# Performance work log

Measured on AMD Instinct MI355X. Metric: run time of the kernel, lower is better.

The kernel has to match this reference:

```python
"""One inference step of a hybrid diffusion / flow-matching backbone (4 trunk layers).

Layer pattern: layer i uses token mixer (i mod 2): 0 -> grouped-query attention with per-head
RMS-normalised q/k and 2-D axial rotary positions on latent tokens, swept in 128-query blocks;
1 -> multi-scale pooling mixer (centred windows 2/4/8/16 on four channel groups, minus token,
per-group linear map, per-channel scale). Every layer is followed by a dense SwiGLU FFN.
Every sub-layer: x <- x + gate * RMSNorm_post(mixer(RMSNorm_pre(x) * (1 + scale) + shift)),
with (shift, scale, gate) from SiLU(cond) through a per-layer linear map; cond = c for latents
and the learned constant c_ctx for context tokens.
Context tokens read only context tokens; latent queries attend in one softmax to all latent keys
plus all cached context keys. Pooling treats context and latents as separate sequences.

Inputs:
  x_prompt  (BATCH, SEQ, D_MODEL)             context tokens of new requests (group i)
  x_sample  (DEC_BATCH, DEC_SEQ, D_MODEL)     noisy latent tokens (group ii)
  c         (DEC_BATCH, D_MODEL)              conditioning vectors of group ii
  cache_k   (DEC_BATCH, N_ATTN_LAYERS, PAST_LEN, N_KV_HEADS, HEAD_DIM)  cached context keys
  cache_v   (DEC_BATCH, N_ATTN_LAYERS, PAST_LEN, N_KV_HEADS, HEAD_DIM)  cached context values
  weights (see setup_inputs)
Outputs (tuple):
  y_prompt  (BATCH, SEQ, D_MODEL)
  y_sample  (DEC_BATCH, DEC_SEQ, D_MODEL)
  new_k     (BATCH, N_ATTN_LAYERS, SEQ, N_KV_HEADS, HEAD_DIM)   context keys of group i
  new_v     (BATCH, N_ATTN_LAYERS, SEQ, N_KV_HEADS, HEAD_DIM)   context values of group i
"""
import jax, jax.numpy as jnp
from jax import lax
import numpy as np

D_MODEL = 1024
BATCH = 32
SEQ = 256
DEPTH = 4
DEC_BATCH = 4
DEC_SEQ = 2048
PAST_LEN = 512

GRID_W = 64
N_MIXERS = 2
N_ATTN_LAYERS = (DEPTH + 1) // 2
N_POOL_LAYERS = DEPTH // 2
HEAD_DIM = 128
N_HEADS = D_MODEL // HEAD_DIM
N_KV_HEADS = 2
Q_W = N_HEADS * HEAD_DIM
KV_W = N_KV_HEADS * HEAD_DIM
QKV_W = Q_W + 2 * KV_W
ROPE_PAIRS = HEAD_DIM // 4
ROPE_BASE = 10000.0
Q_BLOCK = 128
POOL_WINDOWS = (2, 4, 8, 16)
N_POOL_GROUPS = len(POOL_WINDOWS)
POOL_DG = D_MODEL // N_POOL_GROUPS
D_FF = ((8 * D_MODEL // 3 + 255) // 256) * 256
N_MOD = 6
EPS = 1e-6


def rmsnorm(x, g):
    xf = x.astype(jnp.float32)
    y = xf * lax.rsqrt(jnp.mean(xf * xf, axis=-1, keepdims=True) + EPS)
    return (y * g.astype(jnp.float32)).astype(x.dtype)


def modulation(cond, w, b):
    ada = jax.nn.silu(cond) @ w + b
    return ada.reshape(cond.shape[0], 1, N_MOD, D_MODEL)


def modulate(h, shift, scale):
    return h * (1.0 + scale) + shift


def project_qkv(h, w_qkv, qk_g):
    B, T, _ = h.shape
    qkv = h @ w_qkv
    q = qkv[..., :Q_W].reshape(B, T, N_HEADS, HEAD_DIM)
    k = qkv[..., Q_W:Q_W + KV_W].reshape(B, T, N_KV_HEADS, HEAD_DIM)
    v = qkv[..., Q_W + KV_W:].reshape(B, T, N_KV_HEADS, HEAD_DIM)
    return rmsnorm(q, qk_g[0]), rmsnorm(k, qk_g[1]), v


def axial_rope(x):
    B, n, H, _ = x.shape
    rows = n // GRID_W
    row = jnp.broadcast_to(jnp.arange(rows)[:, None], (rows, GRID_W)).reshape(n).astype(jnp.float32)
    col = jnp.broadcast_to(jnp.arange(GRID_W)[None, :], (rows, GRID_W)).reshape(n).astype(jnp.float32)
    inv = ROPE_BASE ** (-jnp.arange(ROPE_PAIRS, dtype=jnp.float32) / ROPE_PAIRS)
    ang = jnp.stack([row[:, None] * inv, col[:, None] * inv], axis=1)
    cos = jnp.cos(ang)[None, :, None]
    sin = jnp.sin(ang)[None, :, None]
    xf = x.astype(jnp.float32).reshape(B, n, H, 2, 2, ROPE_PAIRS)
    x1, x2 = xf[..., 0, :], xf[..., 1, :]
    out = jnp.stack([x1 * cos - x2 * sin, x2 * cos + x1 * sin], axis=-2)
    return out.reshape(x.shape).astype(x.dtype)


def block_attention(q, k, v):
    B, Tq, H, Dh = q.shape
    kvh = k.shape[2]
    G = H // kvh
    nb = Tq // Q_BLOCK
    scale = 1.0 / np.sqrt(Dh)
    kf = k.astype(jnp.float32)
    qb = q.reshape(B, nb, Q_BLOCK, kvh, G, Dh).transpose(1, 0, 2, 3, 4, 5)

    def one_block(qblk):
        s = jnp.einsum('bqkgd,bskd->bkgqs', qblk.astype(jnp.float32), kf) * scale
        p = jax.nn.softmax(s, axis=-1).astype(v.dtype)
        return jnp.einsum('bkgqs,bskd->bqkgd', p, v)

    o = lax.map(one_block, qb)
    return o.transpose(1, 0, 2, 3, 4, 5).reshape(B, Tq, H * Dh)


def multiscale_pool(h, w_pool, pool_scale):
    B, T, D = h.shape
    hf = h.astype(jnp.float32)
    cs = jnp.concatenate([jnp.zeros((B, 1, D), jnp.float32), jnp.cumsum(hf, axis=1)], axis=1)
    t = jnp.arange(T)
    outs = []
    for g, w in enumerate(POOL_WINDOWS):
        lo = jnp.clip(t - w // 2, 0, T)
        hi = jnp.clip(t + w - w // 2, 0, T)
        cnt = (hi - lo).astype(jnp.float32)[None, :, None]
        csg = cs[..., g * POOL_DG:(g + 1) * POOL_DG]
        pooled = (csg[:, hi] - csg[:, lo]) / cnt - hf[..., g * POOL_DG:(g + 1) * POOL_DG]
        outs.append(pooled.astype(h.dtype) @ w_pool[g])
    return jnp.concatenate(outs, axis=-1) * pool_scale


def swiglu(h, w_up, w_down):
    gu = h @ w_up
    return (jax.nn.silu(gu[..., :D_FF]) * gu[..., D_FF:]) @ w_down


def setup_inputs(seed: int = 0) -> dict:
    key = jax.random.key(seed)
    ks = jax.random.split(key, 16)
    f32 = jnp.float32
    nrm = lambda k, s: jax.random.normal(k, s, f32)
    return {
        "x_prompt": nrm(ks[0], (BATCH, SEQ, D_MODEL)),
        "x_sample": nrm(ks[1], (DEC_BATCH, DEC_SEQ, D_MODEL)),
        "c": nrm(ks[2], (DEC_BATCH, D_MODEL)),
        "cache_k": nrm(ks[3], (DEC_BATCH, N_ATTN_LAYERS, PAST_LEN, N_KV_HEADS, HEAD_DIM)),
        "cache_v": nrm(ks[4], (DEC_BATCH, N_ATTN_LAYERS, PAST_LEN, N_KV_HEADS, HEAD_DIM)),
        "c_ctx": nrm(ks[5], (D_MODEL,)),
        "w_ada": nrm(ks[6], (DEPTH, D_MODEL, N_MOD * D_MODEL)) * (0.5 * D_MODEL ** -0.5),
        "b_ada": nrm(ks[7], (DEPTH, N_MOD * D_MODEL)) * 0.02,
        "norm_gains": 1.0 + 0.05 * nrm(ks[8], (DEPTH, 4, D_MODEL)),
        "w_qkv": nrm(ks[9], (N_ATTN_LAYERS, D_MODEL, QKV_W)) * D_MODEL ** -0.5,
        "qk_gains": 1.0 + 0.05 * nrm(ks[10], (N_ATTN_LAYERS, 2, HEAD_DIM)),
        "w_o": nrm(ks[11], (N_ATTN_LAYERS, Q_W, D_MODEL)) * Q_W ** -0.5,
        "w_pool": nrm(ks[12], (N_POOL_LAYERS, N_POOL_GROUPS, POOL_DG, POOL_DG)) * POOL_DG ** -0.5,
        "pool_scale": 0.5 + 0.1 * nrm(ks[13], (N_POOL_LAYERS, D_MODEL)),
        "w_up": nrm(ks[14], (DEPTH, D_MODEL, 2 * D_FF)) * D_MODEL ** -0.5,
        "w_down": nrm(ks[15], (DEPTH, D_FF, D_MODEL)) * D_FF ** -0.5,
    }


def reference(x_prompt, x_sample, c, cache_k, cache_v, c_ctx, w_ada, b_ada, norm_gains,
              w_qkv, qk_gains, w_o, w_pool, pool_scale, w_up, w_down):
    xp = x_prompt
    xs = x_sample
    new_ks = []
    new_vs = []
    for layer in range(DEPTH):
        g = norm_gains[layer]
        mp = modulation(c_ctx[None, :], w_ada[layer], b_ada[layer])
        ms = modulation(c, w_ada[layer], b_ada[layer])
        hp = modulate(rmsnorm(xp, g[0]), mp[:, :, 0], mp[:, :, 1])
        hs = modulate(rmsnorm(xs, g[0]), ms[:, :, 0], ms[:, :, 1])
        if layer % N_MIXERS == 0:
            a = layer // N_MIXERS
            qp, kp, vp = project_qkv(hp, w_qkv[a], qk_gains[a])
            op = block_attention(qp, kp, vp) @ w_o[a]
            new_ks.append(kp)
            new_vs.append(vp)
            qs, ks_, vs_ = project_qkv(hs, w_qkv[a], qk_gains[a])
            qs = axial_rope(qs)
            ks_ = axial_rope(ks_)
            k_all = jnp.concatenate([ks_, cache_k[:, a]], axis=1)
            v_all = jnp.concatenate([vs_, cache_v[:, a]], axis=1)
            os_ = block_attention(qs, k_all, v_all) @ w_o[a]
        else:
            p = layer // N_MIXERS
            op = multiscale_pool(hp, w_pool[p], pool_scale[p])
            os_ = multiscale_pool(hs, w_pool[p], pool_scale[p])
        xp = xp + mp[:, :, 2] * rmsnorm(op, g[1])
        xs = xs + ms[:, :, 2] * rmsnorm(os_, g[1])
        hp = modulate(rmsnorm(xp, g[2]), mp[:, :, 3], mp[:, :, 4])
        hs = modulate(rmsnorm(xs, g[2]), ms[:, :, 3], ms[:, :, 4])
        xp = xp + mp[:, :, 5] * rmsnorm(swiglu(hp, w_up[layer], w_down[layer]), g[3])
        xs = xs + ms[:, :, 5] * rmsnorm(swiglu(hs, w_up[layer], w_down[layer]), g[3])
    new_k = jnp.stack(new_ks, axis=1)
    new_v = jnp.stack(new_vs, axis=1)
    return (xp, xs, new_k, new_v)
```

## Files before the change

kernel.hip:

```cpp
#include <hip/hip_runtime.h>
#include <hip/hip_cooperative_groups.h>
#include <hip/hip_bf16.h>
#include <cstdio>
#include <cstdint>
namespace cg = cooperative_groups;

#define LAS __attribute__((address_space(3)))
typedef unsigned short bf16_t;
typedef short bf16x8 __attribute__((ext_vector_type(8)));
typedef short s16x4 __attribute__((ext_vector_type(4)));
typedef float f32x4 __attribute__((ext_vector_type(4)));
typedef float f32x16 __attribute__((ext_vector_type(16)));
typedef unsigned u32x4 __attribute__((ext_vector_type(4)));
typedef unsigned u32x2 __attribute__((ext_vector_type(2)));

constexpr int DM = 1024, NP = 8192, NS = 8192, NTOK = NP + NS, DFF = 2816, QKVW = 1536, NMODW = 6144;
constexpr int SEQ_P = 256, SEQ_S = 2048, PAST = 512, KV_S = SEQ_S + PAST, KVW = 256;
constexpr float EPS = 1e-6f;
constexpr int NWAVES = 8;

constexpr size_t MiB = 1u << 20;
constexpr size_t WS_WQKV = 1 * MiB;
constexpr size_t WS_WO = 7 * MiB;
constexpr size_t WS_WPOOL = 11 * MiB;
constexpr size_t WS_WUP = 12 * MiB;
constexpr size_t WS_WDN = 56 * MiB;
constexpr size_t WS_MOD = 78 * MiB;
constexpr size_t WS_H = 80 * MiB;
constexpr size_t WS_X16 = 112 * MiB;
constexpr size_t X16_COPY = 32 * MiB;
constexpr size_t WS_MIX = 176 * MiB;
constexpr size_t WS_QKV = WS_MIX;
constexpr size_t WS_KP = WS_MIX + 32 * MiB;
constexpr size_t WS_VP = WS_MIX + 36 * MiB;
constexpr size_t WS_ATTO = WS_MIX + 40 * MiB;
constexpr size_t WS_KS = WS_MIX + 72 * MiB;
constexpr size_t WS_VS = WS_MIX + 82 * MiB;
constexpr size_t WS_ACT = WS_MIX + 92 * MiB;
constexpr size_t KVS_LAYER = 5 * MiB;
constexpr size_t WS_END = WS_MIX + 180 * MiB;

constexpr size_t CTL_ZERO_BYTES = 65536; constexpr int CW_BAR = 4096, CW_SEAM = 8192;
constexpr size_t WS_XB1 = 131072, WS_XB2 = 393216;
constexpr size_t WS_RS = 655360;
constexpr int LDS_BYTES = 147456;

struct Params {
    const float *x_prompt, *x_sample, *c, *cache_k, *cache_v, *c_ctx, *w_ada, *b_ada, *norm_gains, *w_qkv, *qk_gains, *w_o, *w_pool, *pool_scale, *w_up, *w_down;
    float* out; unsigned char* ws;
};

typedef const __attribute__((address_space(4))) Params* KParamsPtr;
__device__ __forceinline__ Params kparams() {
    KParamsPtr q = (KParamsPtr)__builtin_amdgcn_kernarg_segment_ptr(); asm volatile("" : "+s"(q));
    Params p;
    p.x_prompt = q->x_prompt; p.x_sample = q->x_sample; p.c = q->c; p.cache_k = q->cache_k; p.cache_v = q->cache_v; p.c_ctx = q->c_ctx; p.w_ada = q->w_ada; p.b_ada = q->b_ada;
    p.norm_gains = q->norm_gains; p.w_qkv = q->w_qkv; p.qk_gains = q->qk_gains; p.w_o = q->w_o; p.w_pool = q->w_pool; p.pool_scale = q->pool_scale; p.w_up = q->w_up; p.w_down = q->w_down;
    p.out = q->out; p.ws = q->ws;
    return p;
}

__device__ __forceinline__ unsigned cvt_pk_bf16(float lo, float hi) { unsigned r; asm volatile("v_cvt_pk_bf16_f32 %0, %1, %2" : "=v"(r) : "v"(lo), "v"(hi)); return r; }
__device__ __forceinline__ float bf_lo(unsigned u) { return __uint_as_float(u << 16); }
__device__ __forceinline__ float bf_hi(unsigned u) { return __uint_as_float(u & 0xffff0000u); }

__device__ __forceinline__ float sum_xor16(float v) { auto r = __builtin_amdgcn_permlane16_swap(__float_as_uint(v), __float_as_uint(v), false, false); return __uint_as_float(r[0]) + __uint_as_float(r[1]); }
__device__ __forceinline__ float sum_xor32(float v) { auto r = __builtin_amdgcn_permlane32_swap(__float_as_uint(v), __float_as_uint(v), false, false); return __uint_as_float(r[0]) + __uint_as_float(r[1]); }
template <int CTRL> __device__ __forceinline__ float dpp_f(float v) { return __uint_as_float((unsigned)__builtin_amdgcn_update_dpp(0, (int)__float_as_uint(v), CTRL, 0xf, 0xf, true)); }
__device__ __forceinline__ float row16_sum(float v) { v += dpp_f<0x128>(v); v += dpp_f<0x124>(v); v += dpp_f<0x122>(v); v += dpp_f<0x121>(v); return v; }
__device__ __forceinline__ float wave_sum(float v) { return sum_xor32(sum_xor16(row16_sum(v))); }
__device__ __forceinline__ int opaque_tid() { int t = threadIdx.x; asm volatile("" : "+v"(t)); return t; }
__device__ __forceinline__ int vcu();
__device__ __forceinline__ float silu_f(float x) { return x / (1.0f + __expf(-x)); }

namespace pg8 {
constexpr int BM = 256, BK = 64, HALF = 128, HTB = HALF * BK * 2, STAGE_BYTES = 8 * HTB, NXCD = 8, WGM = 8;
__host__ __device__ __forceinline__ int lds_byte(int r, int c) { const int st = (r >> 4) * 2 + (c >> 5), rr = r & 15, cc = c & 31, ob = rr * 64 + cc * 2; return st * 1024 + (ob ^ (((ob >> 9) & 1) << 5)); }
__host__ __device__ __forceinline__ void stage_rc(int b, int& R, int& C) { const int st = b / 1024, sb = b % 1024, swz = sb ^ (((sb >> 9) & 1) << 5); R = (st >> 1) * 16 + swz / 64; C = (st & 1) * 32 + (swz % 64) / 2; }
__host__ __device__ __forceinline__ int perm32(int rho) { const int n = rho >> 4, i = rho & 15; return 8 * (i >> 2) + 4 * n + (i & 3); }

struct Unit { int pm, pn; };
struct Gemm { const bf16_t* A; const bf16_t* Bt; int M, N, K; int lda; int acol; };

struct StaticOrder {
    int nM, nN, nwg, G, c;
    __device__ void init(int M, int N, int G_, int c_) { nM = M / BM; nN = N / BM; nwg = nM * nN; G = G_; c = c_; }
    __device__ bool next(int i, Unit& u) const {
        const long L = (long)i * G + c; if (L >= nwg) return false;
        int wgid = (int)L; { const int q = nwg / NXCD, r = nwg % NXCD, xcd = wgid % NXCD, off = wgid / NXCD; wgid = (xcd < r ? xcd * (q + 1) : r * (q + 1) + (xcd - r) * q) + off; }
        const int nig = WGM * nN, gid = wgid / nig, fm = gid * WGM, gsz = (nM - fm) < WGM ? (nM - fm) : WGM;
        u.pm = fm + ((wgid % nig) % gsz); u.pn = (wgid % nig) / gsz; return true;
    }
};

struct EpiBf16 {
    static constexpr bool PERM = true, AFTER_DRAIN = false;
    bf16_t* O; int ldc;
    __device__ __forceinline__ void operator()(const f32x4 (&acc)[2][2][4][2], const Unit& u, int wr, int wc, int fr, int fq, LAS unsigned char* lds) const {
        const int row0 = u.pm * BM + wr * 64 + fr; const int col0 = u.pn * BM + wc * 32 + 8 * fq;
#pragma unroll
        for (int ai = 0; ai < 2; ++ai)
#pragma unroll
            for (int m = 0; m < 4; ++m) { bf16_t* rowp = O + (size_t)(row0 + ai * HALF + m * 16) * ldc + col0;
#pragma unroll
                for (int bj = 0; bj < 2; ++bj) { const f32x4 v0 = acc[ai][bj][m][0], v1 = acc[ai][bj][m][1];
                    u32x4 w; w.x = cvt_pk_bf16(v0[0], v0[1]); w.y = cvt_pk_bf16(v0[2], v0[3]); w.z = cvt_pk_bf16(v1[0], v1[1]); w.w = cvt_pk_bf16(v1[2], v1[3]);
                    *(u32x4*)(rowp + bj * HALF) = w; } }
    }
};

template <int KIND, bool SMP>
__device__ __forceinline__ void qkv_body(const f32x4 (&acc)[2][2][4][2], const LAS float* XS, bf16_t* dst, int dstride, float* onew, int rl0, int ntok0, int a, f32x4 g1, f32x4 g2, f32x4 inv) {
#pragma unroll
    for (int ai = 0; ai < 2; ++ai)
#pragma unroll
        for (int m = 0; m < 4; ++m) { const int rl = ai * HALF + rl0 + m * 16;
            f32x4 cs, sn;
            if (SMP && KIND < 2) { const int ntok = ntok0 + rl; const float pos = (float)(a == 0 ? (ntok >> 6) : (ntok & 63));
#pragma unroll
                for (int j = 0; j < 4; ++j) { const float rev = __builtin_amdgcn_fractf(pos * inv[j]); sn[j] = __builtin_amdgcn_sinf(rev); cs[j] = __builtin_amdgcn_cosf(rev); } }
#pragma unroll
            for (int bj = 0; bj < 2; ++bj) { f32x4 o1 = acc[ai][bj][m][0], o2 = acc[ai][bj][m][1];
                if (KIND < 2) { const f32x4 ps = *(const LAS f32x4*)(XS + (rl * 2 + bj) * 4); const float rs = __builtin_amdgcn_rsqf(((ps[0] + ps[1]) + (ps[2] + ps[3])) * (1.0f / 128.0f) + 1e-6f);
                    const f32x4 y1 = o1 * rs * g1, y2 = o2 * rs * g2;
                    if (SMP) { o1 = y1 * cs - y2 * sn; o2 = y2 * cs + y1 * sn; } else { o1 = y1; o2 = y2; } }
                u32x2 w1, w2; w1.x = cvt_pk_bf16(o1[0], o1[1]); w1.y = cvt_pk_bf16(o1[2], o1[3]); w2.x = cvt_pk_bf16(o2[0], o2[1]); w2.y = cvt_pk_bf16(o2[2], o2[3]);
                bf16_t* d = dst + rl * dstride + bj * 128; *(u32x2*)d = w1; *(u32x2*)(d + 32) = w2;
                if (KIND > 0 && !SMP) { float* o = onew + rl * 256 + bj * 128; *(f32x4*)o = o1; *(f32x4*)(o + 32) = o2; }
            }
            asm volatile("" ::: "memory"); __builtin_amdgcn_sched_barrier(0);
        }
}
struct EpiQKV {
    static constexpr bool PERM = true, AFTER_DRAIN = false;
    int al;
    __device__ __forceinline__ void operator()(const f32x4 (&acc)[2][2][4][2], const Unit& u, int wr, int wc, int fr, int fq, LAS unsigned char* lds) const {
        const Params kp = kparams();
        LAS float* XS = (LAS float*)(lds + STAGE_BYTES);
        const int pn = u.pn, rowt = u.pm * BM, rl0 = wr * 64 + fr;
        if (pn < 5) {
#pragma unroll
            for (int ai = 0; ai < 2; ++ai)
#pragma unroll
                for (int m = 0; m < 4; ++m)
#pragma unroll
                    for (int bj = 0; bj < 2; ++bj) { const f32x4 a0 = acc[ai][bj][m][0], a1 = acc[ai][bj][m][1];
                        float s = ((a0[0] * a0[0] + a0[1] * a0[1]) + (a0[2] * a0[2] + a0[3] * a0[3])) + ((a1[0] * a1[0] + a1[1] * a1[1]) + (a1[2] * a1[2] + a1[3] * a1[3]));
                        s = sum_xor32(sum_xor16(s));
                        if (fq == 0) XS[((ai * HALF + rl0 + m * 16) * 2 + bj) * 4 + wc] = s; }
        }
        asm volatile("s_waitcnt lgkmcnt(0)" ::: "memory"); __builtin_amdgcn_s_barrier(); asm volatile("" ::: "memory");
        const bool smp = rowt >= 8192;
        const int a = wc >> 1, pp0 = 16 * (wc & 1) + 4 * fq, d0 = 64 * a + pp0;
        f32x4 g1 = (f32x4){1.f, 1.f, 1.f, 1.f}, g2 = g1, inv = g1;
        if (pn < 5) { const float* gq = kp.qk_gains + (size_t)(al * 2 + (pn < 4 ? 0 : 1)) * 128; g1 = *(const f32x4*)(gq + d0); g2 = *(const f32x4*)(gq + d0 + 32);
#pragma unroll
            for (int j = 0; j < 4; ++j) inv[j] = __builtin_amdgcn_exp2f(-(float)(pp0 + j) * (13.287712379549449f / 32.0f)) * 0.15915494309189535f; }
        const int ntok0 = (rowt - 8192) & 2047, bs = (rowt - 8192) >> 11;
        if (pn < 4) { bf16_t* dst = (bf16_t*)(kp.ws + WS_QKV) + (size_t)rowt * 1024 + 2 * pn * 128 + d0;
            if (smp) qkv_body<0, true>(acc, XS, dst, 1024, nullptr, rl0, ntok0, a, g1, g2, inv); else qkv_body<0, false>(acc, XS, dst, 1024, nullptr, rl0, ntok0, a, g1, g2, inv); }
        else { const bool isv = pn == 5;
            bf16_t* dst = smp ? (bf16_t*)(kp.ws + (isv ? WS_VS : WS_KS) + (size_t)al * KVS_LAYER) + ((size_t)bs * 2560 + ntok0) * 256 + d0 : (bf16_t*)(kp.ws + (isv ? WS_VP : WS_KP)) + (size_t)rowt * 256 + d0;
            float* onew = kp.out + (size_t)16384 * 1024 + (isv ? (size_t)32 * 2 * 256 * 256 : 0) + (size_t)((rowt >> 8) * 2 + al) * 65536 + d0;
            if (!isv) { if (smp) qkv_body<1, true>(acc, XS, dst, 256, onew, rl0, ntok0, a, g1, g2, inv); else qkv_body<1, false>(acc, XS, dst, 256, onew, rl0, ntok0, a, g1, g2, inv); }
            else { if (smp) qkv_body<2, true>(acc, XS, dst, 256, onew, rl0, ntok0, a, g1, g2, inv); else qkv_body<2, false>(acc, XS, dst, 256, onew, rl0, ntok0, a, g1, g2, inv); } }
    }
};
struct EpiSwiGLU {
    static constexpr bool PERM = true, AFTER_DRAIN = false;
    bf16_t* O;
    __device__ __forceinline__ void operator()(const f32x4 (&acc)[2][2][4][2], const Unit& u, int wr, int wc, int fr, int fq, LAS unsigned char* lds) const {
        const int row0 = u.pm * BM + wr * 64 + fr; const int col0 = u.pn * 128 + wc * 16 + 4 * fq;
#pragma unroll
        for (int ai = 0; ai < 2; ++ai)
#pragma unroll
            for (int m = 0; m < 4; ++m) { bf16_t* rowp = O + (size_t)(row0 + ai * HALF + m * 16) * DFF + col0;
#pragma unroll
                for (int bj = 0; bj < 2; ++bj) { const f32x4 g = acc[ai][bj][m][0], up = acc[ai][bj][m][1]; f32x4 v;
#pragma unroll
                    for (int j = 0; j < 4; ++j) v[j] = g[j] * __builtin_amdgcn_rcpf(1.0f + __builtin_amdgcn_exp2f(-1.4426950408889634f * g[j])) * up[j];
                    u32x2 w; w.x = cvt_pk_bf16(v[0], v[1]); w.y = cvt_pk_bf16(v[2], v[3]);
                    *(u32x2*)(rowp + bj * 64) = w; } }
    }
};
struct EpiF32 {
    static constexpr bool PERM = false, AFTER_DRAIN = false;
    float* O; int ldc; const float* colscale;
    __device__ __forceinline__ void operator()(const f32x4 (&acc)[2][2][4][2], const Unit& u, int wr, int wc, int fr, int fq, LAS unsigned char* lds) const {
        const int row0 = u.pm * BM + wr * 64 + fr; const int col0 = u.pn * BM + wc * 32 + 4 * fq;
#pragma unroll
        for (int bj = 0; bj < 2; ++bj)
#pragma unroll
            for (int n = 0; n < 2; ++n) { const int col = col0 + bj * HALF + n * 16;
                const f32x4 sc = colscale ? *(const f32x4*)(colscale + col) : (f32x4){1.f, 1.f, 1.f, 1.f};
#pragma unroll
                for (int ai = 0; ai < 2; ++ai)
#pragma unroll
                    for (int m = 0; m < 4; ++m) *(f32x4*)(O + (size_t)(row0 + ai * HALF + m * 16) * ldc + col) = acc[ai][bj][m][n] * sc; }
    }
};

struct PanelSS {
    float* xbuf;
    unsigned* cnt;
    unsigned want;
    __device__ __forceinline__ void run(const float (&part)[2][4], const Unit& u, int wr, int wc, int fr, int fq, LAS unsigned char* lds, int wid, int lane) const {
        LAS float* P = (LAS float*)lds;
        LAS float* S = (LAS float*)(lds + 4096);
#pragma unroll
        for (int ai = 0; ai < 2; ++ai)
#pragma unroll
            for (int m = 0; m < 4; ++m) { float s = part[ai][m]; s = sum_xor32(sum_xor16(s));
                if (fq == 0) P[(ai * HALF + wr * 64 + m * 16 + fr) * 4 + wc] = s; }
        asm volatile("s_waitcnt lgkmcnt(0)" ::: "memory"); __builtin_amdgcn_s_barrier(); asm volatile("" ::: "memory");
        const int row = wid * 32 + (lane & 31);
        if (lane < 32) { const float t = (P[row * 4 + 0] + P[row * 4 + 1]) + (P[row * 4 + 2] + P[row * 4 + 3]);
            __hip_atomic_store(xbuf + (size_t)(u.pm * BM + row) * 4 + u.pn, t, __ATOMIC_RELAXED, __HIP_MEMORY_SCOPE_AGENT); }
        asm volatile("s_waitcnt vmcnt(0)" ::: "memory");
        if (lane == 0) __hip_atomic_fetch_add(cnt + 64 * u.pm, 1u, __ATOMIC_RELAXED, __HIP_MEMORY_SCOPE_AGENT);
        if (wid == 0) {
            unsigned sp = 0;
            for (;;) {
                if ((unsigned)__builtin_amdgcn_readfirstlane(__hip_atomic_load(cnt + 64 * u.pm, __ATOMIC_RELAXED, __HIP_MEMORY_SCOPE_AGENT)) >= want) break;
                if (++sp > (1u << 22)) break;
                __builtin_amdgcn_s_sleep(2);
            }
            __builtin_amdgcn_fence(__ATOMIC_ACQUIRE, "agent");
        }
        asm volatile("s_waitcnt vmcnt(0) lgkmcnt(0)" ::: "memory"); __builtin_amdgcn_s_barrier(); asm volatile("" ::: "memory");
        if (lane < 32) { const float* slot = xbuf + (size_t)(u.pm * BM + row) * 4; float t = 0.f;
#pragma unroll
            for (int q = 0; q < 4; ++q) t += __hip_atomic_load(slot + q, __ATOMIC_RELAXED, __HIP_MEMORY_SCOPE_AGENT);
            S[row] = __builtin_amdgcn_rsqf(t * (1.0f / 1024.0f) + 1e-6f); }
        asm volatile("s_waitcnt lgkmcnt(0)" ::: "memory"); __builtin_amdgcn_s_barrier(); asm volatile("" ::: "memory");
    }
};
struct EpiFused {
    static constexpr bool PERM = true, AFTER_DRAIN = true;
    int l, stage; unsigned want;
    __device__ __forceinline__ void fused(f32x4 (&acc)[2][2][4][2], const Unit& u, int wr, int wc, int fr, int fq, LAS unsigned char* lds, int wid, int lane) const {
        const Params kp = kparams();
        const unsigned kf = want / 32u - 1u, rb = (kf >= 3u && kf <= 6u) ? 1u : 0u, wb = (kf >= 2u && kf <= 5u) ? 1u : 0u;
        const bf16_t* X16 = (const bf16_t*)(kp.ws + WS_X16 + rb * X16_COPY); bf16_t* X16w = (bf16_t*)(kp.ws + WS_X16 + wb * X16_COPY); const float* mod = (const float*)(kp.ws + WS_MOD);
        const float* colscale = (stage == 0 && (l & 1)) ? kp.pool_scale + (size_t)(l >> 1) * 1024 : nullptr;
        const int ln = stage == 0 ? l : (l < 3 ? l + 1 : 3);
        const float* modg = mod + (size_t)l * 5 * 6144; const int gate_idx = stage == 0 ? 2 : 5; const float* g_post = kp.norm_gains + (size_t)(l * 4 + (stage == 0 ? 1 : 3)) * 1024;
        const float* modh = mod + (size_t)ln * 5 * 6144; const int shift_idx = stage == 0 ? 3 : 0; const float* g_pre = kp.norm_gains + (size_t)(ln * 4 + (stage == 0 ? 2 : 0)) * 1024;
        const bool last = (stage == 1 && l == 3);
        const PanelSS st1{(float*)(kp.ws + WS_XB1), (unsigned*)kp.ws + CW_SEAM, want}, st2{(float*)(kp.ws + WS_XB2), (unsigned*)kp.ws + CW_SEAM + 4096, want};
        const LAS float* S = (const LAS float*)(lds + 4096);
        const int col0 = u.pn * BM + wc * 32 + 8 * fq, rowt = u.pm * BM;
        const int cond = rowt < 8192 ? 0 : 1 + ((rowt - 8192) >> 11);
        u32x4 pre[2][4][2];
#pragma unroll
        for (int m = 0; m < 4; ++m) { const bf16_t* xr = X16 + (size_t)(rowt + wr * 64 + m * 16 + fr) * 1024 + col0;
#pragma unroll
            for (int bj = 0; bj < 2; ++bj) pre[0][m][bj] = *(const u32x4*)(xr + bj * HALF); }
        if (colscale) {
#pragma unroll
            for (int bj = 0; bj < 2; ++bj)
#pragma unroll
                for (int n = 0; n < 2; ++n) { const f32x4 sc = *(const f32x4*)(colscale + col0 + bj * HALF + n * 4);
#pragma unroll
                    for (int ai = 0; ai < 2; ++ai)
#pragma unroll
                        for (int m = 0; m < 4; ++m) acc[ai][bj][m][n] *= sc; }
        }
        float part[2][4];
#pragma unroll
        for (int ai = 0; ai < 2; ++ai)
#pragma unroll
            for (int m = 0; m < 4; ++m) { float s = 0.f;
#pragma unroll
                for (int bj = 0; bj < 2; ++bj)
#pragma unroll
                    for (int n = 0; n < 2; ++n) { const f32x4 v = acc[ai][bj][m][n]; s += (v[0] * v[0] + v[1] * v[1]) + (v[2] * v[2] + v[3] * v[3]); }
                part[ai][m] = s; }
        st1.run(part, u, wr, wc, fr, fq, lds, wid, lane);
#pragma unroll
        for (int m = 0; m < 4; ++m) { const bf16_t* xr = X16 + (size_t)(rowt + HALF + wr * 64 + m * 16 + fr) * 1024 + col0;
#pragma unroll
            for (int bj = 0; bj < 2; ++bj) pre[1][m][bj] = *(const u32x4*)(xr + bj * HALF); }
        {
            f32x4 Gv[2][2];
#pragma unroll
            for (int bj = 0; bj < 2; ++bj)
#pragma unroll
                for (int n = 0; n < 2; ++n) { const int col = col0 + bj * HALF + n * 4;
                    Gv[bj][n] = *(const f32x4*)(modg + (size_t)cond * 6144 + gate_idx * 1024 + col) * *(const f32x4*)(g_post + col); }
#pragma unroll
            for (int ai = 0; ai < 2; ++ai)
#pragma unroll
                for (int m = 0; m < 4; ++m) { const float rs = S[ai * HALF + wr * 64 + m * 16 + fr];
#pragma unroll
                    for (int bj = 0; bj < 2; ++bj) { const u32x4 xp = pre[ai][m][bj];
                        const f32x4 xv0 = (f32x4){bf_lo(xp.x), bf_hi(xp.x), bf_lo(xp.y), bf_hi(xp.y)}, xv1 = (f32x4){bf_lo(xp.z), bf_hi(xp.z), bf_lo(xp.w), bf_hi(xp.w)};
                        acc[ai][bj][m][0] = xv0 + Gv[bj][0] * (acc[ai][bj][m][0] * rs); acc[ai][bj][m][1] = xv1 + Gv[bj][1] * (acc[ai][bj][m][1] * rs); } }
        }
        if (!last) {
#pragma unroll
            for (int ai = 0; ai < 2; ++ai)
#pragma unroll
                for (int m = 0; m < 4; ++m) { float s = 0.f;
#pragma unroll
                    for (int bj = 0; bj < 2; ++bj)
#pragma unroll
                        for (int n = 0; n < 2; ++n) { const f32x4 v = acc[ai][bj][m][n]; s += (v[0] * v[0] + v[1] * v[1]) + (v[2] * v[2] + v[3] * v[3]); }
                    part[ai][m] = s; }
            st2.run(part, u, wr, wc, fr, fq, lds, wid, lane);
            asm volatile("" : "+v"(fr), "+v"(fq));
            const int col0 = u.pn * BM + wc * 32 + 8 * fq;
            if (stage == 1 && (l & 1) == 0 && gridDim.x == 256) {
                if (u.pn == 0 && lane < 32) ((float*)(kp.ws + WS_RS))[rowt + wid * 32 + lane] = S[wid * 32 + lane];
#pragma unroll
                for (int ai = 0; ai < 2; ++ai)
#pragma unroll
                    for (int m = 0; m < 4; ++m) { const size_t off = (size_t)(rowt + ai * HALF + wr * 64 + m * 16 + fr) * 1024 + col0;
#pragma unroll
                        for (int bj = 0; bj < 2; ++bj) { const f32x4 x0 = acc[ai][bj][m][0], x1 = acc[ai][bj][m][1];
                            u32x4 xw; xw.x = cvt_pk_bf16(x0[0], x0[1]); xw.y = cvt_pk_bf16(x0[2], x0[3]); xw.z = cvt_pk_bf16(x1[0], x1[1]); xw.w = cvt_pk_bf16(x1[2], x1[3]);
                            *(u32x4*)(X16w + off + bj * HALF) = xw; } }
                return;
            }
            bf16_t* H = (bf16_t*)(kp.ws + WS_H);
            f32x4 Av[2][2], Bv[2][2];
#pragma unroll
            for (int bj = 0; bj < 2; ++bj)
#pragma unroll
                for (int n = 0; n < 2; ++n) { const int col = col0 + bj * HALF + n * 4;
                    Av[bj][n] = *(const f32x4*)(g_pre + col) * (*(const f32x4*)(modh + (size_t)cond * 6144 + (shift_idx + 1) * 1024 + col) + 1.0f);
                    Bv[bj][n] = *(const f32x4*)(modh + (size_t)cond * 6144 + shift_idx * 1024 + col); }
#pragma unroll
// ... 401 lines not shown
    bf16_t* out = P + (size_t)t0 * DM + GI * 256 + lane * 4;
#pragma unroll
    for (int j = 0; j < 32; ++j) { const int tl = tl0 + j; const int lo = tl - half < 0 ? 0 : tl - half, hi = tl + half > T ? T : tl + half; const float inv = 1.0f / (float)(hi - lo);
        const f32x4 o = Av * (S * inv - XH(j + half)); u32x2 w; w.x = cvt_pk_bf16(o[0], o[1]); w.y = cvt_pk_bf16(o[2], o[3]);
        *(u32x2*)(out + (size_t)j * DM) = w;
        if (j < 31) S += XH(j + 2 * half) - XH(j); }
#undef XH
}
__device__ __forceinline__ void pool_local(int l, bf16_t* P, int pm, int pn) {
    const Params p = kparams();
    const int tid = opaque_tid(), lane = tid & 63, wave = __builtin_amdgcn_readfirstlane(tid >> 6);
    const int chunk = pm * 8 + wave, rowt = pm * 256, cond = rowt < NP ? 0 : 1 + ((rowt - NP) >> 11), col = pn * 256 + lane * 4;
    const float* mod = (const float*)(p.ws + WS_MOD) + ((size_t)l * 5 + cond) * NMODW;
    const f32x4 Av = *(const f32x4*)(p.norm_gains + (size_t)(l * 4) * DM + col) * (*(const f32x4*)(mod + DM + col) + 1.0f);
    const bf16_t* X16 = (const bf16_t*)(p.ws + WS_X16 + (l == 3 ? X16_COPY : 0)); const float* RS = (const float*)(p.ws + WS_RS);
    if (pn == 0) pool_item_x<0>(X16, RS, Av, P, chunk, lane); else if (pn == 1) pool_item_x<1>(X16, RS, Av, P, chunk, lane); else if (pn == 2) pool_item_x<2>(X16, RS, Av, P, chunk, lane); else pool_item_x<3>(X16, RS, Av, P, chunk, lane);
    asm volatile("s_waitcnt vmcnt(0)" ::: "memory");
    __builtin_amdgcn_fence(__ATOMIC_ACQUIRE, "agent");
    asm volatile("s_waitcnt vmcnt(0)" ::: "memory");
    __syncthreads();
}
__device__ __forceinline__ void pool_pass(const bf16_t* H, bf16_t* P) {
    const int tid = opaque_tid(), lane = tid & 63, wave = __builtin_amdgcn_readfirstlane(tid >> 6), gw = blockIdx.x * NWAVES + wave, NGW = gridDim.x * NWAVES;
    for (int it = gw; it < (NTOK / 32) * 4; it += NGW) { const int chunk = it >> 2, g = it & 3;
        if (g == 0) pool_item<0>(H, P, chunk, lane); else if (g == 1) pool_item<1>(H, P, chunk, lane); else if (g == 2) pool_item<2>(H, P, chunk, lane); else pool_item<3>(H, P, chunk, lane); }
}

__device__ __forceinline__ void attn_phase(char* lds, int G, int al) {
    const Params p = kparams();
    unsigned char* ws = p.ws;
    const bf16_t* qkv = (const bf16_t*)(ws + WS_QKV); const bf16_t* Kp = (const bf16_t*)(ws + WS_KP); const bf16_t* Ks = (const bf16_t*)(ws + WS_KS + (size_t)al * KVS_LAYER);
    const bf16_t* Vp = (const bf16_t*)(ws + WS_VP); const bf16_t* Vs = (const bf16_t*)(ws + WS_VS + (size_t)al * KVS_LAYER); bf16_t* AO = (bf16_t*)(ws + WS_ATTO);
#pragma unroll 1
    for (int u = vcu(); u < 512; u += G) {
        const bf16_t *Qb, *Kh, *Vh; bf16_t* Ob; int seq;
        if (u < 256) { const int combo = u & 7, b = combo >> 1, kvh = combo & 1, w = u >> 3, hq = kvh * 4 + (w >> 3), qb = w & 7;
            const size_t row0 = (size_t)NP + b * SEQ_S + qb * 256;
            Qb = qkv + row0 * DM + hq * 128; Kh = Ks + (size_t)b * KV_S * KVW + kvh * 128; Vh = Vs + (size_t)b * KV_S * KVW + kvh * 128; Ob = AO + row0 * DM + hq * 128; seq = KV_S; }
        else { const int u2 = u - 256, b = u2 >> 3, hq = u2 & 7, kvh = hq >> 2; const size_t row0 = (size_t)b * SEQ_P;
            Qb = qkv + row0 * DM + hq * 128; Kh = Kp + row0 * KVW + kvh * 128; Vh = Vp + row0 * KVW + kvh * 128; Ob = AO + row0 * DM + hq * 128; seq = SEQ_P; }
        attn::attn_dense_body(Qb, Kh, Vh, Ob, seq, lds);
        __syncthreads();
    }
}


#define XB_TMO      128
#define XB_XCNT(j)  (256  + 64 * (j))
#define XB_XSUB(j)  (1280 + 64 * (j))
#define XB_XGEN(j)  (2304 + 64 * (j))
#define XB_TOP      3328
#define XB_TOPGEN   3392
#define XCD_BAR_WORDS 3456
#define XB_SPIN_CAP (1u << 18)
__device__ __forceinline__ unsigned xb_ld(unsigned* p)              { return __hip_atomic_load(p, __ATOMIC_RELAXED, __HIP_MEMORY_SCOPE_AGENT); }
__device__ __forceinline__ unsigned xb_add(unsigned* p, unsigned v) { return __hip_atomic_fetch_add(p, v, __ATOMIC_RELAXED, __HIP_MEMORY_SCOPE_AGENT); }
__device__ __forceinline__ unsigned xb_xcc_id() { return (unsigned)__builtin_amdgcn_s_getreg((3 << 11) | 20) & 0xFu; }
#define XB_SPIN(cond, bar) do { unsigned _sp = 0; while (cond) { __builtin_amdgcn_s_sleep(1); \
    if ((++_sp & 255u) == 0u) { if (xb_ld(&(bar)[XB_TMO])) break; if (_sp > XB_SPIN_CAP) { atomicAdd(&(bar)[XB_TMO], 1u); break; } } } } while (0)
__device__ __forceinline__ void xcd_barrier_post(unsigned* bar, volatile LAS unsigned* misc) {
    if (opaque_tid() == 0) { const unsigned x = xb_xcc_id(); misc[16] = xb_add(&bar[XB_XCNT(x)], 1u); misc[17] = x; }
}
__device__ __forceinline__ void xcd_barrier_complete(unsigned* bar, unsigned x, unsigned& nloc, unsigned& nx) {
    const unsigned G = gridDim.x * gridDim.y * gridDim.z;
    unsigned sum, cnt, mine, sp = 0u;
    for (;;) {
        sum = 0u; cnt = 0u; mine = 0u;
#pragma unroll
        for (unsigned j = 0; j < 16; ++j) { const unsigned c = xb_ld(&bar[XB_XCNT(j)]); sum += c; cnt += (c > 0u) ? 1u : 0u; mine = (j == x) ? c : mine; }
        if (sum == G) break;
        __builtin_amdgcn_s_sleep(1);
        if ((++sp & 255u) == 0u) { if (xb_ld(&bar[XB_TMO])) break; if (sp > XB_SPIN_CAP) { atomicAdd(&bar[XB_TMO], 1u); break; } }
    }
    nloc = mine > 0u ? mine : 1u; nx = cnt > 0u ? cnt : 1u;
}
__device__ __forceinline__ bool xcd_census_uniform(unsigned* bar) {
    bool ok = (gridDim.x == 256);
#pragma unroll
    for (unsigned j = 0; j < 16; ++j) { const unsigned c = xb_ld(&bar[XB_XCNT(j)]); ok = ok && (j < 8u ? c == 32u : c == 0u); }
    return ok;
}
extern __shared__ __attribute__((aligned(16))) unsigned char lds_raw[];
constexpr int MISC_OFF = 147456 - 128;
#define SEAM_PREFETCH_ISSUE() unsigned pf_v_ = 0u; const int pf_t_ = opaque_tid(); const bool pf_on_ = (pfB != nullptr) && (pf_t_ >= 64); \
    if (pf_on_) { const int i_ = pf_t_ - 64; const char* a_ = (const char*)pfB + (size_t)(i_ >> 1) * (size_t)pfK * 2u + (size_t)(i_ & 1) * 128u; \
        asm volatile("global_load_dword %0, %1, off" : "=v"(pf_v_) : "v"(a_) : "memory"); }
#define SEAM_PREFETCH_RETIRE() if (pf_on_) { asm volatile("s_waitcnt vmcnt(0)" : "+v"(pf_v_) :: "memory"); }
__device__ __forceinline__ void xcd_barrier_now(const bf16_t* pfB = nullptr, int pfK = 0) {
    asm volatile("s_waitcnt vmcnt(0)" ::: "memory");
    __syncthreads();
    SEAM_PREFETCH_ISSUE();
    if (opaque_tid() == 0) {
        const Params kp = kparams();
        unsigned* bar = (unsigned*)kp.ws + CW_BAR; const unsigned x = xb_xcc_id();
        volatile LAS unsigned* st = (volatile LAS unsigned*)((LAS unsigned char*)lds_raw + MISC_OFF + 32);
        __builtin_amdgcn_s_waitcnt(0);
        unsigned nloc = st[0], nx = st[1];
        if (nloc == 0u) { xcd_barrier_complete(bar, x, nloc, nx); st[0] = nloc; st[1] = nx; st[10] = xcd_census_uniform(bar) ? 1u : 0u; }
        const unsigned old = xb_add(&bar[XB_XSUB(x)], 1u);
        const unsigned gen = old / nloc;
        if (old + 1u == (gen + 1u) * nloc) {
            __builtin_amdgcn_fence(__ATOMIC_RELEASE, "agent");
            asm volatile("s_waitcnt vmcnt(0)" ::: "memory");
            const unsigned og = xb_add(&bar[XB_TOP], 1u);
            const unsigned tg = og / nx;
            if (og + 1u == (tg + 1u) * nx) xb_add(&bar[XB_TOPGEN], 1u);
            else XB_SPIN(xb_ld(&bar[XB_TOPGEN]) == tg, bar);
            __builtin_amdgcn_fence(__ATOMIC_ACQUIRE, "agent");
            xb_add(&bar[XB_XGEN(x)], 1u);
            asm volatile("s_waitcnt vmcnt(0)" ::: "memory");
        } else {
            XB_SPIN(xb_ld(&bar[XB_XGEN(x)]) == gen, bar);
            __builtin_amdgcn_fence(__ATOMIC_ACQUIRE, "agent");
            asm volatile("s_waitcnt vmcnt(0)" ::: "memory");
        }
    }
    __syncthreads();
    SEAM_PREFETCH_RETIRE();
}


__device__ __forceinline__ bool census_uniform() { return ((volatile LAS unsigned*)((LAS unsigned char*)lds_raw + MISC_OFF))[18] != 0u; }
__device__ __forceinline__ int vcu() {
    volatile LAS unsigned* misc = (volatile LAS unsigned*)((LAS unsigned char*)lds_raw + MISC_OFF);
    const unsigned v = misc[18] != 0u ? misc[16] * 8u + misc[17] : blockIdx.x;
    return __builtin_amdgcn_readfirstlane((int)v);
}
__device__ __forceinline__ void xcc_barrier_now(const bf16_t* pfB = nullptr, int pfK = 0) {
    if (!census_uniform()) { xcd_barrier_now(pfB, pfK); return; }
    asm volatile("s_waitcnt vmcnt(0)" ::: "memory");
    __syncthreads();
    SEAM_PREFETCH_ISSUE();
    if (opaque_tid() == 0) {
        const Params kp = kparams();
        unsigned* ctl = (unsigned*)kp.ws; unsigned* bar = ctl + CW_BAR; const unsigned x = xb_xcc_id();
        __builtin_amdgcn_s_waitcnt(0);
        const unsigned old = xb_add(&ctl[1024 + 64 * x], 1u);
        const unsigned gen = old / 32u;
        if (old + 1u == (gen + 1u) * 32u) xb_add(&ctl[2048 + 64 * x], 1u);
        else XB_SPIN(xb_ld(&ctl[2048 + 64 * x]) == gen, bar);
        __builtin_amdgcn_fence(__ATOMIC_ACQUIRE, "agent");
        asm volatile("s_waitcnt vmcnt(0)" ::: "memory");
    }
    __syncthreads();
    SEAM_PREFETCH_RETIRE();
}

__device__ __forceinline__ int first_pn(int N) { pg8::StaticOrder S; S.init(NTOK, N, (int)gridDim.x, vcu()); pg8::Unit u; u.pm = 0; u.pn = 0; S.next(0, u); return u.pn; }

__global__ void __launch_bounds__(NWAVES * 64, 2) mega_fwd(Params p_unused) {
    cg::grid_group grid = cg::this_grid();
    LAS unsigned char* lds = (LAS unsigned char*)lds_raw;
    const int G = gridDim.x;
    volatile LAS unsigned* MISC = (volatile LAS unsigned*)(lds + MISC_OFF);
    if (threadIdx.x < 32) MISC[threadIdx.x] = 0u;
    __syncthreads();
    { const Params p = kparams(); xcd_barrier_post((unsigned*)p.ws + CW_BAR, MISC); }

    mod_items(0, 192, (int)blockIdx.x, G, lds);
    if (gridDim.y == 12345u) grid.sync();
    xcd_barrier_now();
    { const Params p = kparams(); const float* mod = (const float*)(p.ws + WS_MOD);
      rowpass(p.x_prompt, p.x_sample, nullptr, nullptr, mod, 5, p.norm_gains, mod, 0, p.norm_gains, (bf16_t*)(p.ws + WS_H), (bf16_t*)(p.ws + WS_X16)); }
    prep_phase(lds);
    xcd_barrier_now();

    unsigned seq = 0;
#pragma unroll 1
    for (int l = 0; l < 4; ++l) {
        if ((l & 1) == 0) {
            const int al = l >> 1;
            { const Params p = kparams();
              pg8::Gemm g{(const bf16_t*)(p.ws + WS_H), (const bf16_t*)(p.ws + WS_WQKV) + (size_t)al * QKVW * DM, NTOK, QKVW, DM, DM, 0};
              pg8::StaticOrder S; S.init(NTOK, QKVW, G, vcu());
              pg8::EpiQKV E{al};
              pg8::gemm_phase<pg8::EpiQKV, pg8::StaticOrder, true>(lds, g, S, E);
            }
            if (l == 0) { const int R = (64 * 6) % G, nidle = R ? G - R : G, bi = R ? vcu() - R : vcu();
                if (bi >= 0) mod_items(192, 768, bi, nidle, lds); }
            xcd_barrier_now();
            attn_phase((char*)lds_raw, G, al);
            { const Params p = kparams(); xcd_barrier_now((const bf16_t*)(p.ws + WS_WO) + (size_t)al * DM * DM + (size_t)first_pn(DM) * 256 * DM, DM); }
        } else {
            const Params p = kparams();
            if (G == 256) { pg8::StaticOrder S; S.init(NTOK, DM, G, vcu()); pg8::Unit u; S.next(0, u);
                pool_local(l, (bf16_t*)(p.ws + WS_QKV), u.pm, u.pn); }
            else { pool_pass((const bf16_t*)(p.ws + WS_H), (bf16_t*)(p.ws + WS_QKV)); xcd_barrier_now(); }
        }
        { const Params p = kparams();
          pg8::Gemm gm;
          if ((l & 1) == 0) gm = pg8::Gemm{(const bf16_t*)(p.ws + WS_ATTO), (const bf16_t*)(p.ws + WS_WO) + (size_t)(l >> 1) * DM * DM, NTOK, DM, DM, DM, 0};
          else gm = pg8::Gemm{(const bf16_t*)(p.ws + WS_QKV), (const bf16_t*)(p.ws + WS_WPOOL) + (size_t)(l >> 1) * DM * 256, NTOK, DM, 256, DM, 256};
          pg8::StaticOrder S; S.init(NTOK, DM, G, vcu());
          pg8::EpiFused E{l, 0, 32u * (seq + 1u)}; ++seq;
          pg8::gemm_phase<pg8::EpiFused, pg8::StaticOrder, false>(lds, gm, S, E); }
        { const Params p = kparams(); xcc_barrier_now((const bf16_t*)(p.ws + WS_WUP) + (size_t)l * 2 * DFF * DM + (size_t)first_pn(2 * DFF) * 256 * DM, DM); }
        { const Params p = kparams();
          pg8::Gemm g{(const bf16_t*)(p.ws + WS_H), (const bf16_t*)(p.ws + WS_WUP) + (size_t)l * 2 * DFF * DM, NTOK, 2 * DFF, DM, DM, 0};
          pg8::StaticOrder S; S.init(NTOK, 2 * DFF, G, vcu());
          pg8::EpiSwiGLU E{(bf16_t*)(p.ws + WS_ACT)};
          pg8::gemm_phase<pg8::EpiSwiGLU, pg8::StaticOrder, true>(lds, g, S, E);
        }
        if (l < 3) { const int R = (64 * 22) % G, nidle = R ? G - R : G; const int bi = R ? vcu() - R : vcu();
            if (bi >= 0) convert_layer_weights(l + 1, bi * NWAVES + __builtin_amdgcn_readfirstlane(opaque_tid() >> 6), nidle * NWAVES, lds); }
        { const Params p = kparams(); const bf16_t* pf = (const bf16_t*)(p.ws + WS_WDN) + (size_t)l * DM * DFF + (size_t)first_pn(DM) * 256 * DFF;
          if (l < 3) xcd_barrier_now(pf, DFF);
          else xcc_barrier_now(pf, DFF); }
        { const Params p = kparams();
          pg8::Gemm g{(const bf16_t*)(p.ws + WS_ACT), (const bf16_t*)(p.ws + WS_WDN) + (size_t)l * DM * DFF, NTOK, DM, DFF, DFF, 0};
          pg8::StaticOrder S; S.init(NTOK, DM, G, vcu());
          pg8::EpiFused E{l, 1, 32u * (seq + 1u)}; ++seq;
          pg8::gemm_phase<pg8::EpiFused, pg8::StaticOrder, false>(lds, g, S, E); }
        if (l < 3) xcc_barrier_now();
    }
}

extern "C" void kernel_launch(void* const* d_in, const int* in_sizes, int n_in, void* d_out, int out_size, void* d_ws, size_t ws_size, hipStream_t stream) {
    static int grid = 0;
    if (grid == 0) {
        if (n_in != 16 || ws_size < WS_END) { fprintf(stderr, "kernel_launch: unexpected n_in %d / ws_size %zu (need %zu)\n", n_in, ws_size, (size_t)WS_END); grid = -1; return; }
        int dev = 0, cus = 0, per_cu = 0;
        if (hipGetDevice(&dev) != hipSuccess || hipDeviceGetAttribute(&cus, hipDeviceAttributeMultiprocessorCount, dev) != hipSuccess) { grid = -1; return; }
        if (hipFuncSetAttribute((const void*)mega_fwd, hipFuncAttributeMaxDynamicSharedMemorySize, LDS_BYTES) != hipSuccess) { fprintf(stderr, "kernel_launch: hipFuncSetAttribute failed\n"); grid = -1; return; }
        if (hipOccupancyMaxActiveBlocksPerMultiprocessor(&per_cu, (const void*)mega_fwd, NWAVES * 64, LDS_BYTES) != hipSuccess || per_cu < 1) { fprintf(stderr, "kernel_launch: occupancy query says %d\n", per_cu); per_cu = 1; }
        (void)hipGetLastError();
        grid = cus;
    }
    if (grid < 0) return;
    if (hipMemsetAsync(d_ws, 0, CTL_ZERO_BYTES, stream) != hipSuccess) { fprintf(stderr, "kernel_launch: memset failed\n"); return; }
    Params p{};
    p.x_prompt = (const float*)d_in[0]; p.x_sample = (const float*)d_in[1]; p.c = (const float*)d_in[2]; p.cache_k = (const float*)d_in[3]; p.cache_v = (const float*)d_in[4];
    p.c_ctx = (const float*)d_in[5]; p.w_ada = (const float*)d_in[6]; p.b_ada = (const float*)d_in[7]; p.norm_gains = (const float*)d_in[8]; p.w_qkv = (const float*)d_in[9];
    p.qk_gains = (const float*)d_in[10]; p.w_o = (const float*)d_in[11]; p.w_pool = (const float*)d_in[12]; p.pool_scale = (const float*)d_in[13]; p.w_up = (const float*)d_in[14]; p.w_down = (const float*)d_in[15];
    p.out = (float*)d_out; p.ws = (unsigned char*)d_ws;
    void* args[] = {&p};
    const hipError_t e = hipLaunchCooperativeKernel((const void*)mega_fwd, dim3(grid), dim3(NWAVES * 64), args, LDS_BYTES, stream);
    if (e != hipSuccess) fprintf(stderr, "kernel_launch: cooperative launch failed: %s (grid %d)\n", hipGetErrorString(e), grid);
}
```

Baseline: 1.709 ms.

## Replace panel counter sync with tagged per-slot reduction and drop seam prefetch

The cross-block row-sum-of-squares exchange in the fused epilogue now writes 64-bit tagged slots (epoch tag plus float) and each wave polls its own four slots until all carry the current tag. This replaces the store, atomic counter increment, single-wave spin and block barrier. The slot buffers move to a new workspace region that is zeroed at kernel start. Separately, the weight-prefetch loads issued inside the grid barriers are removed. This trades fewer atomics and barriers for more polling traffic per lane, and loses the warm-up of the next GEMM's weights.

```diff
diff --git a/kernel.hip b/kernel.hip
--- a/kernel.hip
+++ b/kernel.hip
@@ -41,7 +41,7 @@
 constexpr size_t WS_END = WS_MIX + 180 * MiB;
 
 constexpr size_t CTL_ZERO_BYTES = 65536; constexpr int CW_BAR = 4096, CW_SEAM = 8192;
-constexpr size_t WS_XB1 = 131072, WS_XB2 = 393216;
+constexpr size_t WS_XB1 = 79 * MiB, WS_XB2 = 79 * MiB + 524288;
 constexpr size_t WS_RS = 655360;
 constexpr int LDS_BYTES = 147456;
 
@@ -201,9 +201,8 @@
 };
 
 struct PanelSS {
-    float* xbuf;
-    unsigned* cnt;
-    unsigned want;
+    unsigned long long* gran;
+    unsigned tag;
     __device__ __forceinline__ void run(const float (&part)[2][4], const Unit& u, int wr, int wc, int fr, int fq, LAS unsigned char* lds, int wid, int lane) const {
         LAS float* P = (LAS float*)lds;
         LAS float* S = (LAS float*)(lds + 4096);
@@ -214,24 +213,20 @@
                 if (fq == 0) P[(ai * HALF + wr * 64 + m * 16 + fr) * 4 + wc] = s; }
         asm volatile("s_waitcnt lgkmcnt(0)" ::: "memory"); __builtin_amdgcn_s_barrier(); asm volatile("" ::: "memory");
         const int row = wid * 32 + (lane & 31);
+        unsigned long long* g = gran + (size_t)(u.pm * BM + row) * 4;
         if (lane < 32) { const float t = (P[row * 4 + 0] + P[row * 4 + 1]) + (P[row * 4 + 2] + P[row * 4 + 3]);
-            __hip_atomic_store(xbuf + (size_t)(u.pm * BM + row) * 4 + u.pn, t, __ATOMIC_RELAXED, __HIP_MEMORY_SCOPE_AGENT); }
-        asm volatile("s_waitcnt vmcnt(0)" ::: "memory");
-        if (lane == 0) __hip_atomic_fetch_add(cnt + 64 * u.pm, 1u, __ATOMIC_RELAXED, __HIP_MEMORY_SCOPE_AGENT);
-        if (wid == 0) {
-            unsigned sp = 0;
-            for (;;) {
-                if ((unsigned)__builtin_amdgcn_readfirstlane(__hip_atomic_load(cnt + 64 * u.pm, __ATOMIC_RELAXED, __HIP_MEMORY_SCOPE_AGENT)) >= want) break;
-                if (++sp > (1u << 22)) break;
-                __builtin_amdgcn_s_sleep(2);
-            }
-            __builtin_amdgcn_fence(__ATOMIC_ACQUIRE, "agent");
-        }
-        asm volatile("s_waitcnt vmcnt(0) lgkmcnt(0)" ::: "memory"); __builtin_amdgcn_s_barrier(); asm volatile("" ::: "memory");
-        if (lane < 32) { const float* slot = xbuf + (size_t)(u.pm * BM + row) * 4; float t = 0.f;
-#pragma unroll
-            for (int q = 0; q < 4; ++q) t += __hip_atomic_load(slot + q, __ATOMIC_RELAXED, __HIP_MEMORY_SCOPE_AGENT);
-            S[row] = __builtin_amdgcn_rsqf(t * (1.0f / 1024.0f) + 1e-6f); }
+            __hip_atomic_store(g + u.pn, ((unsigned long long)tag << 32) | (unsigned long long)__float_as_uint(t), __ATOMIC_RELAXED, __HIP_MEMORY_SCOPE_AGENT); }
+        float tot = 0.f;
+        for (unsigned spins = 0;;) {
+            bool ok = true; tot = 0.f;
+            if (lane < 32) {
+#pragma unroll
+                for (int q = 0; q < 4; ++q) { const unsigned long long x = __hip_atomic_load(g + q, __ATOMIC_RELAXED, __HIP_MEMORY_SCOPE_AGENT); ok = ok && ((unsigned)(x >> 32) == tag); tot += __uint_as_float((unsigned)x); } }
+            if (__all(ok)) break;
+            if (++spins > (1u << 20)) break;
+            __builtin_amdgcn_s_sleep(1);
+        }
+        if (lane < 32) S[row] = __builtin_amdgcn_rsqf(tot * (1.0f / 1024.0f) + 1e-6f);
         asm volatile("s_waitcnt lgkmcnt(0)" ::: "memory"); __builtin_amdgcn_s_barrier(); asm volatile("" ::: "memory");
     }
 };
@@ -247,7 +242,7 @@
         const float* modg = mod + (size_t)l * 5 * 6144; const int gate_idx = stage == 0 ? 2 : 5; const float* g_post = kp.norm_gains + (size_t)(l * 4 + (stage == 0 ? 1 : 3)) * 1024;
         const float* modh = mod + (size_t)ln * 5 * 6144; const int shift_idx = stage == 0 ? 3 : 0; const float* g_pre = kp.norm_gains + (size_t)(ln * 4 + (stage == 0 ? 2 : 0)) * 1024;
         const bool last = (stage == 1 && l == 3);
-        const PanelSS st1{(float*)(kp.ws + WS_XB1), (unsigned*)kp.ws + CW_SEAM, want}, st2{(float*)(kp.ws + WS_XB2), (unsigned*)kp.ws + CW_SEAM + 4096, want};
+        const PanelSS st1{(unsigned long long*)(kp.ws + WS_XB1), 2u * kf + 1u}, st2{(unsigned long long*)(kp.ws + WS_XB2), 2u * kf + 2u};
         const LAS float* S = (const LAS float*)(lds + 4096);
         const int col0 = u.pn * BM + wc * 32 + 8 * fq, rowt = u.pm * BM;
         const int cond = rowt < 8192 ? 0 : 1 + ((rowt - 8192) >> 11);
@@ -815,14 +810,9 @@
 }
 extern __shared__ __attribute__((aligned(16))) unsigned char lds_raw[];
 constexpr int MISC_OFF = 147456 - 128;
-#define SEAM_PREFETCH_ISSUE() unsigned pf_v_ = 0u; const int pf_t_ = opaque_tid(); const bool pf_on_ = (pfB != nullptr) && (pf_t_ >= 64); \
-    if (pf_on_) { const int i_ = pf_t_ - 64; const char* a_ = (const char*)pfB + (size_t)(i_ >> 1) * (size_t)pfK * 2u + (size_t)(i_ & 1) * 128u; \
-        asm volatile("global_load_dword %0, %1, off" : "=v"(pf_v_) : "v"(a_) : "memory"); }
-#define SEAM_PREFETCH_RETIRE() if (pf_on_) { asm volatile("s_waitcnt vmcnt(0)" : "+v"(pf_v_) :: "memory"); }
-__device__ __forceinline__ void xcd_barrier_now(const bf16_t* pfB = nullptr, int pfK = 0) {
+__device__ __forceinline__ void xcd_barrier_now() {
     asm volatile("s_waitcnt vmcnt(0)" ::: "memory");
     __syncthreads();
-    SEAM_PREFETCH_ISSUE();
     if (opaque_tid() == 0) {
         const Params kp = kparams();
         unsigned* bar = (unsigned*)kp.ws + CW_BAR; const unsigned x = xb_xcc_id();
@@ -849,7 +839,6 @@
         }
     }
     __syncthreads();
-    SEAM_PREFETCH_RETIRE();
 }
 
 
@@ -859,11 +848,10 @@
     const unsigned v = misc[18] != 0u ? misc[16] * 8u + misc[17] : blockIdx.x;
     return __builtin_amdgcn_readfirstlane((int)v);
 }
-__device__ __forceinline__ void xcc_barrier_now(const bf16_t* pfB = nullptr, int pfK = 0) {
-    if (!census_uniform()) { xcd_barrier_now(pfB, pfK); return; }
+__device__ __forceinline__ void xcc_barrier_now() {
+    if (!census_uniform()) { xcd_barrier_now(); return; }
     asm volatile("s_waitcnt vmcnt(0)" ::: "memory");
     __syncthreads();
-    SEAM_PREFETCH_ISSUE();
     if (opaque_tid() == 0) {
         const Params kp = kparams();
         unsigned* ctl = (unsigned*)kp.ws; unsigned* bar = ctl + CW_BAR; const unsigned x = xb_xcc_id();
@@ -876,10 +864,7 @@
         asm volatile("s_waitcnt vmcnt(0)" ::: "memory");
     }
     __syncthreads();
-    SEAM_PREFETCH_RETIRE();
-}
-
-__device__ __forceinline__ int first_pn(int N) { pg8::StaticOrder S; S.init(NTOK, N, (int)gridDim.x, vcu()); pg8::Unit u; u.pm = 0; u.pn = 0; S.next(0, u); return u.pn; }
+}
 
 __global__ void __launch_bounds__(NWAVES * 64, 2) mega_fwd(Params p_unused) {
     cg::grid_group grid = cg::this_grid();
@@ -890,6 +875,8 @@
     __syncthreads();
     { const Params p = kparams(); xcd_barrier_post((unsigned*)p.ws + CW_BAR, MISC); }
 
+    { const Params p = kparams(); u32x4* z = (u32x4*)(p.ws + WS_XB1);
+      for (int i = (int)blockIdx.x * (NWAVES * 64) + (int)threadIdx.x; i < (int)(2 * 524288 / 16); i += G * NWAVES * 64) z[i] = (u32x4){0u, 0u, 0u, 0u}; }
     mod_items(0, 192, (int)blockIdx.x, G, lds);
     if (gridDim.y == 12345u) grid.sync();
     xcd_barrier_now();
@@ -913,7 +900,7 @@
                 if (bi >= 0) mod_items(192, 768, bi, nidle, lds); }
             xcd_barrier_now();
             attn_phase((char*)lds_raw, G, al);
-            { const Params p = kparams(); xcd_barrier_now((const bf16_t*)(p.ws + WS_WO) + (size_t)al * DM * DM + (size_t)first_pn(DM) * 256 * DM, DM); }
+            xcd_barrier_now();
         } else {
             const Params p = kparams();
             if (G == 256) { pg8::StaticOrder S; S.init(NTOK, DM, G, vcu()); pg8::Unit u; S.next(0, u);
@@ -927,7 +914,7 @@
           pg8::StaticOrder S; S.init(NTOK, DM, G, vcu());
           pg8::EpiFused E{l, 0, 32u * (seq + 1u)}; ++seq;
           pg8::gemm_phase<pg8::EpiFused, pg8::StaticOrder, false>(lds, gm, S, E); }
-        { const Params p = kparams(); xcc_barrier_now((const bf16_t*)(p.ws + WS_WUP) + (size_t)l * 2 * DFF * DM + (size_t)first_pn(2 * DFF) * 256 * DM, DM); }
+        xcc_barrier_now();
         { const Params p = kparams();
           pg8::Gemm g{(const bf16_t*)(p.ws + WS_H), (const bf16_t*)(p.ws + WS_WUP) + (size_t)l * 2 * DFF * DM, NTOK, 2 * DFF, DM, DM, 0};
           pg8::StaticOrder S; S.init(NTOK, 2 * DFF, G, vcu());
@@ -936,9 +923,8 @@
         }
         if (l < 3) { const int R = (64 * 22) % G, nidle = R ? G - R : G; const int bi = R ? vcu() - R : vcu();
             if (bi >= 0) convert_layer_weights(l + 1, bi * NWAVES + __builtin_amdgcn_readfirstlane(opaque_tid() >> 6), nidle * NWAVES, lds); }
-        { const Params p = kparams(); const bf16_t* pf = (const bf16_t*)(p.ws + WS_WDN) + (size_t)l * DM * DFF + (size_t)first_pn(DM) * 256 * DFF;
-          if (l < 3) xcd_barrier_now(pf, DFF);
-          else xcc_barrier_now(pf, DFF); }
+        if (l < 3) xcd_barrier_now();
+        else xcc_barrier_now();
         { const Params p = kparams();
           pg8::Gemm g{(const bf16_t*)(p.ws + WS_ACT), (const bf16_t*)(p.ws + WS_WDN) + (size_t)l * DM * DFF, NTOK, DM, DFF, DFF, 0};
           pg8::StaticOrder S; S.init(NTOK, DM, G, vcu());
```

Result: no change. 1.699 ms (median of 2 runs) (-0.6%).
